# Optimization experiments

Hardware: AMD Instinct MI355X
Metric: run time of the kernel (lower is better)

Reference implementation:

```python
"""One layer of a hybrid decoder trunk with parallel head groups (Hymba-style).

Inputs:
  x : (BATCH, SEQ, D_MODEL) float32 residual stream
  p : (DEPTH, BATCH, SEQ, 256) float32 per-layer input embeddings
  per-layer weights stacked on a leading DEPTH axis.
Output: (BATCH, SEQ, D_MODEL).

Layer i:
  xn   = RMSNorm(h)
  proj = xn @ W_in   (one combined projection, columns partitioned among head groups)
  group A (Gated DeltaNet, 8 heads): short causal conv + SiLU on q/k/v, L2-normed q/k,
         per-head decay g = -exp(A_log) softplus(a + dt_bias), beta = sigmoid(b),
         chunked gated delta rule, gated RMSNorm with SiLU(z)
  group B (MoBA, 8 heads): QK-norm, NoPE, blocks of 256 keys, top-min(3, #past) past blocks
         chosen by q . mean(k_block), plus own block (causal), attention over gathered blocks
  h = h + concat(A, B) @ W_o
  h = h + SwiGLU(RMSNorm(h))
  h = h + sigmoid(RMSNorm(h) @ W_pg) * (p[i] @ W_pp)
"""
import jax, jax.numpy as jnp
from jax import lax
import numpy as np

D_MODEL = 2048
BATCH = 2
SEQ = 16384
DEPTH = 1

PLE_DIM = 256
GDN_HEADS = 8
GDN_DK = 128
GDN_DV = 128
GDN_CONV = 4
GDN_CHUNK = 64
MOBA_HEADS = 8
MOBA_DH = 128
MOBA_BLOCK = 256
MOBA_TOPK = 3
MOBA_Q_BLOCK = 64
D_FF = -(-8 * D_MODEL // (3 * 256)) * 256
RMS_EPS = 1e-6
GDN_QK_W = GDN_HEADS * GDN_DK
GDN_V_W = GDN_HEADS * GDN_DV
MOBA_W = MOBA_HEADS * MOBA_DH
MIX_W = GDN_V_W + MOBA_W
IN_SPLITS = (GDN_QK_W, GDN_QK_W, GDN_V_W, GDN_V_W, GDN_HEADS, GDN_HEADS, MOBA_W, MOBA_W, MOBA_W)
IN_W = sum(IN_SPLITS)
CONV_W = 2 * GDN_QK_W + GDN_V_W


def rms_norm(x, w, eps=RMS_EPS):
    x32 = x.astype(jnp.float32)
    y = x32 * lax.rsqrt(jnp.mean(x32 * x32, axis=-1, keepdims=True) + eps)
    return (y * w.astype(jnp.float32)).astype(x.dtype)


def l2_norm(x, eps=1e-6):
    return x * lax.rsqrt(jnp.sum(x * x, axis=-1, keepdims=True) + eps)


def causal_short_conv(x, w):
    K = w.shape[1]
    T = x.shape[1]
    xp = jnp.pad(x, ((0, 0), (K - 1, 0), (0, 0)))
    out = xp[:, 0:T] * w[:, 0]
    for j in range(1, K):
        out = out + xp[:, j:j + T] * w[:, j]
    return out


def chunk_gated_delta_rule(q, k, v, g, beta):
    B, T, H, Dk = q.shape
    Dv = v.shape[-1]
    C = GDN_CHUNK
    NC = T // C
    to_chunks = lambda t: t.reshape(B, NC, C, H, t.shape[-1]).transpose(0, 3, 1, 2, 4)
    q, k, v = to_chunks(q), to_chunks(k), to_chunks(v)
    g = g.reshape(B, NC, C, H).transpose(0, 3, 1, 2)
    beta = beta.reshape(B, NC, C, H).transpose(0, 3, 1, 2)
    gc = jnp.cumsum(g, axis=-1)
    tril = jnp.tril(jnp.ones((C, C), dtype=bool))
    strict = jnp.tril(jnp.ones((C, C), dtype=bool), -1)
    decay = jnp.exp(jnp.where(tril, gc[..., :, None] - gc[..., None, :], -jnp.inf))
    k_beta = k * beta[..., None]
    v_beta = v * beta[..., None]
    A = jnp.where(strict, jnp.einsum('bhncd,bhnsd->bhncs', k_beta, k) * decay, 0.0)
    eye = jnp.eye(C, dtype=A.dtype)
    Tm = lax.linalg.triangular_solve(eye + A, jnp.broadcast_to(eye, A.shape),
                                     left_side=True, lower=True)
    u = jnp.einsum('bhncs,bhnse->bhnce', Tm, v_beta)
    w = jnp.einsum('bhncs,bhnsd->bhncd', Tm, k_beta * jnp.exp(gc)[..., None])
    qk = jnp.where(tril, jnp.einsum('bhncd,bhnsd->bhncs', q, k) * decay, 0.0)
    g_last = gc[..., -1]
    k_dec = k * jnp.exp(g_last[..., None] - gc)[..., None]
    q_dec = q * jnp.exp(gc)[..., None]
    xs = tuple(jnp.moveaxis(t, 2, 0) for t in (q_dec, k_dec, u, w, qk, g_last))

    def step(S, inp):
        q_c, k_c, u_c, w_c, qk_c, gl = inp
        v_new = u_c - jnp.einsum('bhcd,bhde->bhce', w_c, S)
        o_c = jnp.einsum('bhcd,bhde->bhce', q_c, S) + jnp.einsum('bhcs,bhse->bhce', qk_c, v_new)
        S = S * jnp.exp(gl)[..., None, None] + jnp.einsum('bhcd,bhce->bhde', k_c, v_new)
        return S, o_c

    S0 = jnp.zeros((B, H, Dk, Dv), jnp.float32)
    _, o = lax.scan(step, S0, xs)
    return o.transpose(1, 0, 3, 2, 4).reshape(B, T, H, Dv)


def gated_deltanet(q, k, v, z, b, a, conv_w, A_log, dt_bias, norm_w):
    B, T, _ = q.shape
    dtype = q.dtype
    qkv = jax.nn.silu(causal_short_conv(jnp.concatenate([q, k, v], axis=-1), conv_w))
    q, k, v = jnp.split(qkv, [GDN_QK_W, 2 * GDN_QK_W], axis=-1)
    q = l2_norm(q.reshape(B, T, GDN_HEADS, GDN_DK).astype(jnp.float32)) * (GDN_DK ** -0.5)
    k = l2_norm(k.reshape(B, T, GDN_HEADS, GDN_DK).astype(jnp.float32))
    v = v.reshape(B, T, GDN_HEADS, GDN_DV).astype(jnp.float32)
    beta = jax.nn.sigmoid(b.astype(jnp.float32))
    g = -jnp.exp(A_log.astype(jnp.float32)) * jax.nn.softplus(a.astype(jnp.float32) + dt_bias.astype(jnp.float32))
    o = chunk_gated_delta_rule(q, k, v, g, beta)
    zh = z.reshape(B, T, GDN_HEADS, GDN_DV).astype(jnp.float32)
    o = rms_norm(o, norm_w) * jax.nn.silu(zh)
    return o.reshape(B, T, GDN_V_W).astype(dtype)


def moba_attention(q, k, v, q_gain, k_gain):
    B, T, _ = q.shape
    H, D, BLK, QB = MOBA_HEADS, MOBA_DH, MOBA_BLOCK, MOBA_Q_BLOCK
    heads = lambda t: t.reshape(B, T, H, D)
    q = rms_norm(heads(q), q_gain)
    k = rms_norm(heads(k), k_gain)
    v = heads(v)
    Tp = -(-T // BLK) * BLK
    pad = ((0, 0), (0, Tp - T), (0, 0), (0, 0))
    q, k, v = [jnp.pad(t, pad).transpose(0, 2, 1, 3) for t in (q, k, v)]
    NB = Tp // BLK
    kb = k.reshape(B, H, NB, BLK, D)
    vb = v.reshape(B, H, NB, BLK, D)
    k_mean = jnp.mean(kb.astype(jnp.float32), axis=3)
    q_blk = jnp.arange(Tp) // BLK
    gate = jnp.einsum('bhtd,bhnd->bhtn', q.astype(jnp.float32), k_mean)
    past = jnp.arange(NB)[None, :] < q_blk[:, None]
    gate = jnp.where(past, gate, -jnp.inf)
    n_sel = min(MOBA_TOPK, NB)
    _, sel = lax.top_k(gate, n_sel)
    valid = sel < q_blk[:, None]
    NQ = Tp // QB
    q_s = q.reshape(B, H, NQ, QB, D).transpose(2, 0, 1, 3, 4)
    sel_s = sel.reshape(B, H, NQ, QB, n_sel).transpose(2, 0, 1, 3, 4)
    valid_s = valid.reshape(B, H, NQ, QB, n_sel).transpose(2, 0, 1, 3, 4)
    b_ix = jnp.arange(B)[:, None, None, None]
    h_ix = jnp.arange(H)[None, :, None, None]
    scale = D ** -0.5

    def query_block(args):
        qi, q_c, sel_c, valid_c = args
        q0 = qi * QB
        own = q0 // BLK
        k_own = lax.dynamic_index_in_dim(kb, own, axis=2, keepdims=False)
        v_own = lax.dynamic_index_in_dim(vb, own, axis=2, keepdims=False)
        k_sel = kb[b_ix, h_ix, sel_c]
        v_sel = vb[b_ix, h_ix, sel_c]
        s_sel = jnp.einsum('bhqd,bhqnkd->bhqnk', q_c, k_sel, preferred_element_type=jnp.float32) * scale
        s_sel = jnp.where(valid_c[..., None], s_sel, -jnp.inf).reshape(B, H, QB, n_sel * BLK)
        s_own = jnp.einsum('bhqd,bhkd->bhqk', q_c, k_own, preferred_element_type=jnp.float32) * scale
        causal = (own * BLK + jnp.arange(BLK))[None, :] <= (q0 + jnp.arange(QB))[:, None]
        s_own = jnp.where(causal, s_own, -jnp.inf)
        probs = jax.nn.softmax(jnp.concatenate([s_sel, s_own], axis=-1), axis=-1).astype(v.dtype)
        p_sel = probs[..., :n_sel * BLK].reshape(B, H, QB, n_sel, BLK)
        p_own = probs[..., n_sel * BLK:]
        return (jnp.einsum('bhqnk,bhqnkd->bhqd', p_sel, v_sel)
                + jnp.einsum('bhqk,bhkd->bhqd', p_own, v_own))

    o = lax.map(query_block, (jnp.arange(NQ), q_s, sel_s, valid_s))
    o = o.transpose(1, 0, 3, 2, 4).reshape(B, Tp, H * D)
    return o[:, :T]


def setup_inputs(seed: int = 0) -> dict:
    key = jax.random.key(seed)
    ks = jax.random.split(key, 20)
    f32 = jnp.float32
    nrm = lambda k, shape, s: jax.random.normal(k, shape, f32) * s
    gain = lambda k, shape: 1.0 + 0.02 * jax.random.normal(k, shape, f32)
    dt = jnp.exp(jax.random.uniform(ks[6], (DEPTH, GDN_HEADS), f32, np.log(1e-3), np.log(1e-1)))
    return {
        "x": jax.random.normal(ks[0], (BATCH, SEQ, D_MODEL), f32),
        "p": jax.random.normal(ks[1], (DEPTH, BATCH, SEQ, PLE_DIM), f32),
        "attn_norm": gain(ks[2], (DEPTH, D_MODEL)),
        "w_in": nrm(ks[3], (DEPTH, D_MODEL, IN_W), D_MODEL ** -0.5),
        "conv_w": nrm(ks[4], (DEPTH, CONV_W, GDN_CONV), GDN_CONV ** -0.5),
        "A_log": jnp.log(jax.random.uniform(ks[5], (DEPTH, GDN_HEADS), f32, 1.0, 16.0)),
        "dt_bias": dt + jnp.log(-jnp.expm1(-dt)),
        "gdn_norm": gain(ks[7], (DEPTH, GDN_DV)),
        "q_norm": gain(ks[8], (DEPTH, MOBA_DH)),
        "k_norm": gain(ks[9], (DEPTH, MOBA_DH)),
        "w_o": nrm(ks[10], (DEPTH, MIX_W, D_MODEL), MIX_W ** -0.5),
        "ffn_norm": gain(ks[11], (DEPTH, D_MODEL)),
        "w_gate": nrm(ks[12], (DEPTH, D_MODEL, D_FF), D_MODEL ** -0.5),
        "w_up": nrm(ks[13], (DEPTH, D_MODEL, D_FF), D_MODEL ** -0.5),
        "w_down": nrm(ks[14], (DEPTH, D_FF, D_MODEL), D_FF ** -0.5),
        "ple_norm": gain(ks[15], (DEPTH, D_MODEL)),
        "w_ple_gate": nrm(ks[16], (DEPTH, D_MODEL, D_MODEL), D_MODEL ** -0.5),
        "w_ple_proj": nrm(ks[17], (DEPTH, PLE_DIM, D_MODEL), PLE_DIM ** -0.5),
    }


def reference(x, p, attn_norm, w_in, conv_w, A_log, dt_bias, gdn_norm, q_norm, k_norm,
              w_o, ffn_norm, w_gate, w_up, w_down, ple_norm, w_ple_gate, w_ple_proj):
    h = x
    split_at = list(np.cumsum(IN_SPLITS)[:-1])
    for i in range(DEPTH):
        xn = rms_norm(h, attn_norm[i])
        proj = xn @ w_in[i]
        gq, gk, gv, gz, gb, ga, mq, mk, mv = jnp.split(proj, split_at, axis=-1)
        o_gdn = gated_deltanet(gq, gk, gv, gz, gb, ga, conv_w[i], A_log[i], dt_bias[i], gdn_norm[i])
        o_moba = moba_attention(mq, mk, mv, q_norm[i], k_norm[i])
        h = h + jnp.concatenate([o_gdn, o_moba], axis=-1) @ w_o[i]
        hn = rms_norm(h, ffn_norm[i])
        h = h + (jax.nn.silu(hn @ w_gate[i]) * (hn @ w_up[i])) @ w_down[i]
        gate = jax.nn.sigmoid(rms_norm(h, ple_norm[i]) @ w_ple_gate[i])
        h = h + gate * (p[i] @ w_ple_proj[i])
    return h
```

## Files before the change

### kernel.hip

```cpp
#include <hip/hip_runtime.h>
#include <hip/hip_cooperative_groups.h>
#include <cstdio>
namespace cg = cooperative_groups;

#define LAS __attribute__((address_space(3)))
#define DI __device__ __forceinline__
typedef unsigned short bf16_t;
typedef short bf16x8 __attribute__((ext_vector_type(8)));
typedef float f32x4 __attribute__((ext_vector_type(4)));
typedef float f32x2 __attribute__((ext_vector_type(2)));
typedef unsigned u32x4 __attribute__((ext_vector_type(4)));
typedef unsigned u32x2 __attribute__((ext_vector_type(2)));
typedef __bf16 bfv2 __attribute__((ext_vector_type(2)));

constexpr int DM = 2048, TT = 16384, MT = 32768, NPJ = 7168, FF = 5632, INW = 7184;
constexpr int OFF_GQ = 0, OFF_GK = 1024, OFF_GV = 2048, OFF_GZ = 3072, OFF_MQ = 4096, OFF_MK = 5120, OFF_MV = 6144;
constexpr int LISTN = 516096;
constexpr int NTHREADS = 512;
constexpr int LDS_BYTES = 163840;

constexpr size_t WS_CTL   = 0;
constexpr size_t WS_CNT   = 4096;
constexpr size_t WS_SS1   = 8192;
constexpr size_t WS_SS2   = WS_SS1 + 131072;
// ... 28 lines not shown

DI unsigned pk2(float a, float b) { f32x2 v = {a, b}; bfv2 r = __builtin_convertvector(v, bfv2); return __builtin_bit_cast(unsigned, r); }
DI bf16_t f2bf(float a) { return (bf16_t)(pk2(a, 0.f) & 0xffffu); }
DI float bflo(unsigned w) { return __uint_as_float(w << 16); }
DI float bfhi(unsigned w) { return __uint_as_float(w & 0xffff0000u); }
DI float bf2f(bf16_t v) { return __uint_as_float(((unsigned)v) << 16); }
DI bf16x8 pack8(const f32x4& a, const f32x4& b) { u32x4 w; w.x = pk2(a[0], a[1]); w.y = pk2(a[2], a[3]); w.z = pk2(b[0], b[1]); w.w = pk2(b[2], b[3]); return __builtin_bit_cast(bf16x8, w); }
DI bf16x8 cat8(u32x2 lo, u32x2 hi) { u32x4 w; w.x = lo.x; w.y = lo.y; w.z = hi.x; w.w = hi.y; return __builtin_bit_cast(bf16x8, w); }
DI f32x4 mfma16(bf16x8 a, bf16x8 b, f32x4 c) { return __builtin_amdgcn_mfma_f32_16x16x32_bf16(a, b, c, 0, 0, 0); }
DI int perm4(int d4) { return d4 < 16 ? 2 * d4 : 2 * (d4 - 16) + 4; }
DI float dpp_f(float v, int ctrl_sel) { int x = __float_as_int(v); int r;
    if (ctrl_sel == 0) r = __builtin_amdgcn_mov_dpp(x, 0xB1, 0xf, 0xf, true); else if (ctrl_sel == 1) r = __builtin_amdgcn_mov_dpp(x, 0x4E, 0xf, 0xf, true);
    else if (ctrl_sel == 2) r = __builtin_amdgcn_mov_dpp(x, 0x141, 0xf, 0xf, true); else r = __builtin_amdgcn_mov_dpp(x, 0x140, 0xf, 0xf, true);
    return __int_as_float(r); }
DI float row16_sum(float v) { v += dpp_f(v, 0); v += dpp_f(v, 1); v += dpp_f(v, 2); v += dpp_f(v, 3); return v; }
DI float silu_f(float v) { return v / (1.f + __expf(-v)); }
DI float sigm_f(float v) { return 1.f / (1.f + __expf(-v)); }

DI int opq_tid() { int t = threadIdx.x; asm volatile("" : "+v"(t)); return t; }

namespace pg8 {
constexpr int BM = 256, BK = 64, HALF = 128, HTB = HALF * BK * 2, STAGE_BYTES = 8 * HTB, NXCD = 8, WGM = 8;
DI int lds_byte(int r, int c) { const int st = (r >> 4) * 2 + (c >> 5), rr = r & 15, cc = c & 31, ob = rr * 64 + cc * 2; return st * 1024 + (ob ^ (((ob >> 9) & 1) << 5)); }
DI void stage_rc(int b, int& R, int& C) { const int st = b / 1024, sb = b % 1024, swz = sb ^ (((sb >> 9) & 1) << 5); R = (st >> 1) * 16 + swz / 64; C = (st & 1) * 32 + (swz % 64) / 2; }
DI int perm32(int rho) { const int n = rho >> 4, i = rho & 15; return 8 * (i >> 2) + 4 * n + (i & 3); }
struct Unit { int pm, pn; };
struct Gemm { const bf16_t* A; const bf16_t* Bt; int M, N, K; };
struct StaticOrder {
    int nM, nN, nwg, G, c;
    DI void init(int M, int N, int G_, int c_) { nM = M / BM; nN = N / BM; nwg = nM * nN; G = G_; c = c_; }
    DI bool next(int i, Unit& u) const {
        const long L = (long)i * G + c; if (L >= nwg) return false;
        int wgid = (int)L; { const int q = nwg / NXCD, r = nwg % NXCD, xcd = wgid % NXCD, off = wgid / NXCD; wgid = (xcd < r ? xcd * (q + 1) : r * (q + 1) + (xcd - r) * q) + off; }
        const int nig = WGM * nN, gid = wgid / nig, fm = gid * WGM, gsz = (nM - fm) < WGM ? (nM - fm) : WGM;
        u.pm = fm + ((wgid % nig) % gsz); u.pn = (wgid % nig) / gsz; return true;
    }
};

template <class Epi>
DI void gemm_phase(LAS unsigned char* lds, const Gemm g, const StaticOrder& S, const Epi& E) {
    const int tid = opq_tid(), wid = __builtin_amdgcn_readfirstlane(tid >> 6), lane = tid & 63, wr = wid >> 2, wc = wid & 3, fr = lane & 15, fq = lane >> 4;
    const int K = g.K, nt = K / BK;
    unsigned voffA[2], voffB[2];
#pragma unroll
    for (int i = 0; i < 2; ++i) { int R, C; stage_rc(tid * 16 + i * 8192, R, C); const int Rb = Epi::PERM ? ((R & ~31) + perm32(R & 31)) : R;
        voffA[i] = (unsigned)(R * K + C) * 2u; voffB[i] = (unsigned)(Rb * K + C) * 2u; }
    const size_t kstep = (size_t)(BK * 2);
    const size_t hstep = (size_t)HALF * K * 2;
    const size_t tstep = 2 * hstep;
    const unsigned ldsw = (unsigned)wid * 1024u;
    const int aoff = lds_byte(wr * 64 + fr, fq * 8), boff = lds_byte(wc * 32 + fr, fq * 8);
#define PG8_SA(b, h) (((b) * 2 + (h)) * HTB)
#define PG8_SB(b, h) ((4 + (b) * 2 + (h)) * HTB)
#define PG8_STAGE(bufoff, gbase, voff) do { _Pragma("unroll") for (int _i = 0; _i < 2; ++_i) \
        __builtin_amdgcn_global_load_lds((const unsigned*)((const char*)(gbase) + (voff)[_i]), (LAS unsigned*)(lds + (bufoff) + ldsw + _i * 8192), 16, 0, 0); } while (0)
// ... 6 lines not shown
#define PG8_BAR __builtin_amdgcn_s_barrier()
#define PG8_SCHED __builtin_amdgcn_sched_barrier(0)
    Unit cur, nxt; int ui = 0;
    if (!S.next(0, cur)) return;
    f32x4 acc[2][2][4][2];
#pragma unroll
    for (int a = 0; a < 2; ++a)
#pragma unroll
        for (int b = 0; b < 2; ++b)
#pragma unroll
            for (int m = 0; m < 4; ++m)
#pragma unroll
                for (int n = 0; n < 2; ++n) acc[a][b][m][n] = (f32x4){0.f, 0.f, 0.f, 0.f};
    bf16x8 At[4][2], B0[2][2], B1[2][2];
    const char* cA = (const char*)g.A + (size_t)cur.pm * tstep; const char* cB = (const char*)g.Bt + (size_t)cur.pn * tstep;
    PG8_STAGE(PG8_SB(0, 0), cB, voffB); PG8_STAGE(PG8_SA(0, 0), cA, voffA); PG8_STAGE(PG8_SB(0, 1), cB + hstep, voffB); PG8_STAGE(PG8_SA(0, 1), cA + hstep, voffA);
    if (wr == 1) PG8_BAR;
    PG8_WAIT_V(4); PG8_BAR;
    PG8_STAGE(PG8_SB(1, 0), cB + kstep, voffB); PG8_STAGE(PG8_SA(1, 0), cA + kstep, voffA); PG8_STAGE(PG8_SB(1, 1), cB + hstep + kstep, voffB);
    PG8_WAIT_V(6); PG8_BAR;
    for (;;) {
        const bool has_next = S.next(ui + 1, nxt);
        const char* nA = has_next ? (const char*)g.A + (size_t)nxt.pm * tstep : cA; const char* nB = has_next ? (const char*)g.Bt + (size_t)nxt.pn * tstep : cB;
        for (int t = 0; t < nt; t += 2) {
            const bool last = (t == nt - 2);
            const char* a1 = cA + (size_t)(t + 1) * kstep;
            const char* a2 = last ? nA : cA + (size_t)(t + 2) * kstep; const char* b2 = last ? nB : cB + (size_t)(t + 2) * kstep;
            const char* a3 = a2 + kstep; const char* b3 = b2 + kstep;
            PG8_LDB(B0, 0, 0); PG8_SCHED; PG8_LDA(At, 0, 0); PG8_STAGE(PG8_SA(1, 1), a1 + hstep, voffA);
            PG8_WAIT_L(8); PG8_BAR; PG8_WAIT_L(0); PG8_MMA(0, 0, At, B0); PG8_BAR; PG8_SCHED;
            PG8_LDB(B1, 0, 1); PG8_STAGE(PG8_SB(0, 0), b2, voffB);
            PG8_BAR; PG8_WAIT_L(0); PG8_MMA(0, 1, At, B1); PG8_BAR;
            PG8_LDA(At, 0, 1); PG8_STAGE(PG8_SA(0, 0), a2, voffA);
            PG8_BAR; PG8_WAIT_L(0); PG8_MMA(1, 0, At, B0); PG8_BAR; PG8_SCHED;
            PG8_STAGE(PG8_SB(0, 1), b2 + hstep, voffB);
            PG8_WAIT_V(6); PG8_BAR; PG8_MMA(1, 1, At, B1); PG8_BAR;
            PG8_LDB(B0, 1, 0); PG8_SCHED; PG8_LDA(At, 1, 0); PG8_STAGE(PG8_SA(0, 1), a2 + hstep, voffA);
            PG8_WAIT_L(8); PG8_BAR; PG8_WAIT_L(0); PG8_MMA(0, 0, At, B0); PG8_BAR; PG8_SCHED;
            PG8_LDB(B1, 1, 1); PG8_STAGE(PG8_SB(1, 0), b3, voffB);
            PG8_BAR; PG8_WAIT_L(0); PG8_MMA(0, 1, At, B1); PG8_BAR;
            PG8_LDA(At, 1, 1); PG8_STAGE(PG8_SA(1, 0), a3, voffA);
            PG8_BAR; PG8_WAIT_L(0); PG8_MMA(1, 0, At, B0); PG8_BAR; PG8_SCHED;
            PG8_STAGE(PG8_SB(1, 1), b3 + hstep, voffB);
            PG8_WAIT_V(6); PG8_BAR; PG8_MMA(1, 1, At, B1); PG8_BAR;
        }
        E(acc, cur, wr, wc, fr, fq);
        if (!has_next) break;
#pragma unroll
        for (int a = 0; a < 2; ++a)
#pragma unroll
            for (int b = 0; b < 2; ++b)
#pragma unroll
                for (int m = 0; m < 4; ++m)
#pragma unroll
                    for (int n = 0; n < 2; ++n) acc[a][b][m][n] = (f32x4){0.f, 0.f, 0.f, 0.f};
        cur = nxt; cA = nA; cB = nB; ++ui;
    }
    PG8_WAIT_V(0);
    if (wr == 0) PG8_BAR;
    PG8_BAR;
#undef PG8_SA
#undef PG8_SB
#undef PG8_STAGE
#undef PG8_LDA
#undef PG8_LDB
#undef PG8_MMA
#undef PG8_WAIT_V
#undef PG8_WAIT_L
#undef PG8_BAR
#undef PG8_SCHED
}
}
using pg8::Unit;

struct EpiProj {
    static constexpr bool PERM = true;
    bf16_t* O; bf16_t* halo;
    DI void operator()(const f32x4 (&acc)[2][2][4][2], const Unit& u, int wr, int wc, int fr, int fq) const {
        const int row0 = u.pm * 256 + wr * 64 + fr, col0 = u.pn * 256 + wc * 32 + 8 * fq;
#pragma unroll
        for (int ai = 0; ai < 2; ++ai)
#pragma unroll
            for (int m = 0; m < 4; ++m) { const int row = row0 + ai * 128 + m * 16; bf16_t* rowp = O + (size_t)row * NPJ + col0;
#pragma unroll
                for (int bj = 0; bj < 2; ++bj) { const f32x4 v0 = acc[ai][bj][m][0], v1 = acc[ai][bj][m][1];
                    u32x4 w; w.x = pk2(v0[0], v0[1]); w.y = pk2(v0[2], v0[3]); w.z = pk2(v1[0], v1[1]); w.w = pk2(v1[2], v1[3]);
                    *(u32x4*)(rowp + bj * 128) = w;
                    if (m == 3 && fr >= 13 && u.pn < 12) *(u32x4*)(halo + ((size_t)((row >> 6) + 1) * 3 + (fr - 13)) * 3072 + col0 + bj * 128) = w; } }
    }
};
struct EpiPlainBf16 {
    static constexpr bool PERM = true;
    bf16_t* O; int ldc;
    DI void operator()(const f32x4 (&acc)[2][2][4][2], const Unit& u, int wr, int wc, int fr, int fq) const {
        const int row0 = u.pm * 256 + wr * 64 + fr, col0 = u.pn * 256 + wc * 32 + 8 * fq;
#pragma unroll
        for (int ai = 0; ai < 2; ++ai)
#pragma unroll
            for (int m = 0; m < 4; ++m) { bf16_t* rowp = O + (size_t)(row0 + ai * 128 + m * 16) * ldc + col0;
#pragma unroll
                for (int bj = 0; bj < 2; ++bj) { const f32x4 v0 = acc[ai][bj][m][0], v1 = acc[ai][bj][m][1];
                    u32x4 w; w.x = pk2(v0[0], v0[1]); w.y = pk2(v0[2], v0[3]); w.z = pk2(v1[0], v1[1]); w.w = pk2(v1[2], v1[3]);
                    *(u32x4*)(rowp + bj * 128) = w; } }
    }
};
struct EpiResid {
    static constexpr bool PERM = false;
    const float* base; float* out; bf16_t* hb; float* ss;
    DI void operator()(const f32x4 (&acc)[2][2][4][2], const Unit& u, int wr, int wc, int fr, int fq) const {
        const int row0 = u.pm * 256 + wr * 64 + fr, col0 = u.pn * 256 + wc * 32 + 4 * fq;
#pragma unroll
        for (int ai = 0; ai < 2; ++ai) { f32x4 bs[4][4];
#pragma unroll
            for (int m = 0; m < 4; ++m)
#pragma unroll
                for (int q = 0; q < 4; ++q) bs[m][q] = *(const f32x4*)(base + (size_t)(row0 + ai * 128 + m * 16) * DM + col0 + (q >> 1) * 128 + (q & 1) * 16);
#pragma unroll
            for (int m = 0; m < 4; ++m) { const int row = row0 + ai * 128 + m * 16; const size_t off = (size_t)row * DM + col0; float s = 0.f;
#pragma unroll
                for (int q = 0; q < 4; ++q) { const f32x4 hv = bs[m][q] + acc[ai][q >> 1][m][q & 1];
                        *(f32x4*)(out + off + (q >> 1) * 128 + (q & 1) * 16) = hv; u32x2 w; w.x = pk2(hv[0], hv[1]); w.y = pk2(hv[2], hv[3]);
                        *(u32x2*)(hb + off + (q >> 1) * 128 + (q & 1) * 16) = w; s += (hv[0] * hv[0] + hv[1] * hv[1]) + (hv[2] * hv[2] + hv[3] * hv[3]); }
                s += __shfl_xor(s, 16); s += __shfl_xor(s, 32);
                if (fq == 0) atomicAdd(ss + row, s); }
            asm volatile("" ::: "memory"); }
    }
};
struct EpiAct {
    static constexpr bool PERM = true;
    bf16_t* O; const float* ss;
    DI void operator()(const f32x4 (&acc)[2][2][4][2], const Unit& u, int wr, int wc, int fr, int fq) const {
        const int row0 = u.pm * 256 + wr * 64 + fr, col0 = u.pn * 128 + wc * 32 + 8 * fq;
        float rs[8];
#pragma unroll
        for (int g = 0; g < 8; ++g) rs[g] = ss[row0 + (g >> 2) * 128 + (g & 3) * 16];
#pragma unroll
        for (int ai = 0; ai < 2; ++ai)
#pragma unroll
            for (int m = 0; m < 4; ++m) { const int row = row0 + ai * 128 + m * 16; const float r = rsqrtf(rs[ai * 4 + m] * (1.f / 2048.f) + 1e-6f);
                float a[8];
#pragma unroll
                for (int n = 0; n < 2; ++n)
#pragma unroll
                    for (int j = 0; j < 4; ++j) { const float gv = r * acc[ai][0][m][n][j], uv = r * acc[ai][1][m][n][j]; a[n * 4 + j] = silu_f(gv) * uv; }
                u32x4 w; w.x = pk2(a[0], a[1]); w.y = pk2(a[2], a[3]); w.z = pk2(a[4], a[5]); w.w = pk2(a[6], a[7]);
                *(u32x4*)(O + (size_t)row * FF + col0) = w; }
    }
};
struct EpiOut {
    static constexpr bool PERM = false;
    float* out; const bf16_t* pp; const float* ss;
    DI void operator()(const f32x4 (&acc)[2][2][4][2], const Unit& u, int wr, int wc, int fr, int fq) const {
        const int row0 = u.pm * 256 + wr * 64 + fr, col0 = u.pn * 256 + wc * 32 + 4 * fq;
        float rs[8];
#pragma unroll
        for (int g = 0; g < 8; ++g) rs[g] = ss[row0 + (g >> 2) * 128 + (g & 3) * 16];
#pragma unroll
        for (int ai = 0; ai < 2; ++ai) { f32x4 hv[4][4]; u32x2 pw[4][4];
#pragma unroll
            for (int m = 0; m < 4; ++m)
#pragma unroll
                for (int q = 0; q < 4; ++q) { const size_t o2 = (size_t)(row0 + ai * 128 + m * 16) * DM + col0 + (q >> 1) * 128 + (q & 1) * 16; hv[m][q] = *(const f32x4*)(out + o2); pw[m][q] = *(const u32x2*)(pp + o2); }
#pragma unroll
            for (int m = 0; m < 4; ++m) { const int row = row0 + ai * 128 + m * 16; const size_t off = (size_t)row * DM + col0; const float r = rsqrtf(rs[ai * 4 + m] * (1.f / 2048.f) + 1e-6f);
#pragma unroll
                for (int q = 0; q < 4; ++q) { const f32x4 a = acc[ai][q >> 1][m][q & 1]; f32x4 o;
                        o[0] = hv[m][q][0] + sigm_f(r * a[0]) * bflo(pw[m][q].x); o[1] = hv[m][q][1] + sigm_f(r * a[1]) * bfhi(pw[m][q].x);
                        o[2] = hv[m][q][2] + sigm_f(r * a[2]) * bflo(pw[m][q].y); o[3] = hv[m][q][3] + sigm_f(r * a[3]) * bfhi(pw[m][q].y);
                        *(f32x4*)(out + off + (q >> 1) * 128 + (q & 1) * 16) = o; } }
            asm volatile("" ::: "memory"); }
    }
};

DI void tconv_tile(const float* __restrict__ src, int ld, int c0, int k0, bf16_t* __restrict__ dst, int dK, int n0, const float* __restrict__ nw, LAS float* tl) {
    const int tid = opq_tid();
    f32x4 v[8];
#pragma unroll
    for (int i = 0; i < 8; ++i) v[i] = *(const f32x4*)(src + (size_t)(k0 + (tid >> 4) + 32 * i) * ld + c0 + (tid & 15) * 4);
#pragma unroll
    for (int i = 0; i < 8; ++i) { const int k = (tid >> 4) + 32 * i; const float sc = nw ? nw[k0 + k] : 1.f;
        LAS float* q = tl + k * 65 + (tid & 15) * 4; q[0] = v[i][0] * sc; q[1] = v[i][1] * sc; q[2] = v[i][2] * sc; q[3] = v[i][3] * sc; }
    __syncthreads();
    { const int n = tid >> 3, kq = (tid & 7) * 8;
#pragma unroll
      for (int j = 0; j < 4; ++j) { const int ks = kq + 64 * j; float f[8];
// ... 305 lines not shown
#pragma unroll
    for (int i = 0; i < 4; ++i) uc[i] = un[i];
    G2_LOAD(stA, 1);
    __syncthreads();
    for (int n2 = 0; n2 < 256; n2 += 2) {
#pragma unroll
      for (int hf2 = 0; hf2 < 2; ++hf2) {
        const int n = n2 + hf2; Stage& LDs = hf2 ? stA : stB; Stage& STs = hf2 ? stB : stA;
        const int cur = hf2, t0 = b * TT + n * 64; LAS unsigned char* Bf = lds + cur * G2_BUF;
        { const int n2c = n + 2 < 256 ? n + 2 : 255, n1c = n + 1 < 256 ? n + 1 : 255; G2_LOAD(LDs, n2c); UN_LOAD(n1c); }
        const float egl = egl_n; egl_n = GL[bh * 256 + (n + 1 < 256 ? n + 1 : 255)];
        f32x4 Pm[4], Om[4];
#pragma unroll
        for (int mt = 0; mt < 4; ++mt) { Pm[mt] = (f32x4){0.f, 0.f, 0.f, 0.f}; Om[mt] = (f32x4){0.f, 0.f, 0.f, 0.f}; }
#define SBAR __builtin_amdgcn_sched_barrier(0)
#define LD_X4(dst, base_, mp_, hf_) do { const int o0_ = (16 * (2 * (mp_)) + fr) * 288 + (64 * (hf_) + 8 * fq) * 2; \
        dst[0] = *(const LAS bf16x8*)(Bf + base_ + o0_); dst[1] = *(const LAS bf16x8*)(Bf + base_ + o0_ + 4608); \
        dst[2] = *(const LAS bf16x8*)(Bf + base_ + o0_ + 64); dst[3] = *(const LAS bf16x8*)(Bf + base_ + o0_ + 4608 + 64); } while (0)
#define MM_X4(src, A0_, A1_) do { A0_ = mfma16(src[0], sb0, A0_); A1_ = mfma16(src[1], sb0, A1_); A0_ = mfma16(src[2], sb1, A0_); A1_ = mfma16(src[3], sb1, A1_); } while (0)
#define LD_PAIR(dst, base_, p_) do { const int o0_ = (16 * (2 * (p_)) + fr) * 160 + (8 * fq) * 2; \
        dst[0] = *(const LAS bf16x8*)(Bf + base_ + o0_); dst[1] = *(const LAS bf16x8*)(Bf + base_ + o0_ + 2560); \
        dst[2] = *(const LAS bf16x8*)(Bf + base_ + o0_ + 64); dst[3] = *(const LAS bf16x8*)(Bf + base_ + o0_ + 2560 + 64); } while (0)
#define MM_PAIR(src, A0_, A1_) do { A0_ = mfma16(src[0], Vb[0], A0_); A1_ = mfma16(src[1], Vb[0], A1_); A0_ = mfma16(src[2], Vb[1], A0_); A1_ = mfma16(src[3], Vb[1], A1_); } while (0)
        bf16x8 fa[4], fb[4];
        LD_X4(fa, G2_W, 0, 0);
        { const bf16x8 sb0 = pack8(S[0], S[1]), sb1 = pack8(S[2], S[3]);
          LD_X4(fb, G2_W, 1, 0); SBAR; MM_X4(fa, Pm[0], Pm[1]); SBAR;
          LD_X4(fa, G2_W, 0, 1); SBAR; MM_X4(fb, Pm[2], Pm[3]); SBAR; }
        { const bf16x8 sb0 = pack8(S[4], S[5]), sb1 = pack8(S[6], S[7]);
          LD_X4(fb, G2_W, 1, 1); SBAR; MM_X4(fa, Pm[0], Pm[1]); SBAR;
          LD_X4(fa, G2_Q, 0, 0); SBAR; MM_X4(fb, Pm[2], Pm[3]); SBAR; }
        f32x4 vn[4];
#pragma unroll
        for (int mt = 0; mt < 4; ++mt) { vn[mt][0] = bflo(uc[mt].x) - Pm[mt][0]; vn[mt][1] = bfhi(uc[mt].x) - Pm[mt][1]; vn[mt][2] = bflo(uc[mt].y) - Pm[mt][2]; vn[mt][3] = bfhi(uc[mt].y) - Pm[mt][3]; }
        bf16x8 Vb[2];
#pragma unroll
        for (int k2 = 0; k2 < 2; ++k2) Vb[k2] = pack8(vn[2 * k2], vn[2 * k2 + 1]);
        { const bf16x8 sb0 = pack8(S[0], S[1]), sb1 = pack8(S[2], S[3]);
          LD_X4(fb, G2_Q, 1, 0); SBAR; MM_X4(fa, Om[0], Om[1]); SBAR;
          LD_X4(fa, G2_Q, 0, 1); SBAR; MM_X4(fb, Om[2], Om[3]); SBAR; }
        { const bf16x8 sb0 = pack8(S[4], S[5]), sb1 = pack8(S[6], S[7]);
          LD_X4(fb, G2_Q, 1, 1); SBAR; MM_X4(fa, Om[0], Om[1]); SBAR;
          LD_PAIR(fa, G2_QK, 0); SBAR; MM_X4(fb, Om[2], Om[3]); SBAR; }
#pragma unroll
        for (int dt = 0; dt < 8; ++dt) S[dt] = S[dt] * egl;
        SBAR;
        LD_PAIR(fb, G2_QK, 1); SBAR; MM_PAIR(fa, Om[0], Om[1]); SBAR;
        LD_PAIR(fa, G2_KD, 0); SBAR; MM_PAIR(fb, Om[2], Om[3]); SBAR;
        LD_PAIR(fb, G2_KD, 1); SBAR; MM_PAIR(fa, S[0], S[1]); SBAR;
        LD_PAIR(fa, G2_KD, 2); SBAR; MM_PAIR(fb, S[2], S[3]); SBAR;
        LD_PAIR(fb, G2_KD, 3); SBAR; MM_PAIR(fa, S[4], S[5]); SBAR;
        MM_PAIR(fb, S[6], S[7]); SBAR;
#undef LD_X4
#undef MM_X4
#undef LD_PAIR
#undef MM_PAIR
#undef SBAR
        { G2_STORE(STs, cur ^ 1);
#pragma unroll
            for (int i = 0; i < 4; ++i) uc[i] = un[i]; }
        { LAS bf16_t* OTW = (LAS bf16_t*)(lds + G2_RED + w * 2048);
#pragma unroll
          for (int mt = 0; mt < 4; ++mt)
#pragma unroll
            for (int j = 0; j < 4; ++j) OTW[(16 * mt + 4 * fq + j) * 16 + fr] = f2bf(Om[mt][j]);
#pragma unroll
          for (int i = 0; i < 2; ++i) { const int row = (lane >> 1) + 32 * i, hv = lane & 1;
              bf16_t* mp_ = mix + (size_t)(t0 + row) * DM + h * 128 + 16 * w + 8 * hv; const u32x4 ov_ = *(const LAS u32x4*)(OTW + row * 16 + hv * 8);
              asm volatile("global_store_dwordx4 %0, %1, off" :: "v"(mp_), "v"(ov_) : "memory"); } }
        __syncthreads();
      }
// ... 135 lines not shown
                o[0] += ww * bflo(raw.x); o[1] += ww * bfhi(raw.x); o[2] += ww * bflo(raw.y); o[3] += ww * bfhi(raw.y); o[4] += ww * bflo(raw.z); o[5] += ww * bfhi(raw.z); o[6] += ww * bflo(raw.w); o[7] += ww * bfhi(raw.w); } }
        u32x4 wv; wv.x = pk2(o[0], o[1]); wv.y = pk2(o[2], o[3]); wv.z = pk2(o[4], o[5]); wv.w = pk2(o[6], o[7]);
        *(u32x4*)(mix + (size_t)(b * TT + t) * DM + 1024 + h * 128 + sg * 8) = wv; }
}

__global__ void __launch_bounds__(NTHREADS) hybrid_fwd(Params P) {
    extern __shared__ __attribute__((aligned(16))) unsigned char smem[];
    LAS unsigned char* lds = (LAS unsigned char*)smem;
    cg::grid_group grid = cg::this_grid();
    unsigned char* ws = P.ws; const int G = gridDim.x, bx = blockIdx.x;
    bf16_t* R0 = (bf16_t*)(ws + WS_R0); bf16_t* R1 = (bf16_t*)(ws + WS_R1); bf16_t* R2 = (bf16_t*)(ws + WS_R2);
    float* ss1 = (float*)(ws + WS_SS1); float* ss2 = (float*)(ws + WS_SS2);

    phase_prep(P, lds);
    grid.sync();
    { pg8::Gemm g{R0, (const bf16_t*)(ws + WS_WIN), MT, NPJ, DM}; pg8::StaticOrder S; S.init(MT, NPJ, G, bx); EpiProj E{R1, (bf16_t*)(ws + WS_HALO)}; pg8::gemm_phase(lds, g, S, E); }
    phase_ba(P);
    grid.sync();
    phase_gdn_prep(P, lds);
    phase_moba_prep(P, lds);
    grid.sync();
    phase_moba_select(P, lds);
    grid.sync();
    if (bx < 16) phase_gdn_scan(P, lds, bx);
    phase_moba_attn(P, lds);
    if (bx >= 16) phase_wconv_late(P, lds, bx - 16, G - 16);
    grid.sync();
    phase_moba_combine(P);
    grid.sync();
    { pg8::Gemm g{R2, (const bf16_t*)(ws + WS_WO), MT, DM, DM}; pg8::StaticOrder S; S.init(MT, DM, G, bx); EpiResid E{P.x, P.out, R0, ss1}; pg8::gemm_phase(lds, g, S, E); }
    grid.sync();
    { pg8::Gemm g{R0, (const bf16_t*)(ws + WS_WGU), MT, 2 * FF, DM}; pg8::StaticOrder S; S.init(MT, 2 * FF, G, bx); EpiAct E{R1, ss1}; pg8::gemm_phase(lds, g, S, E); }
    grid.sync();
    { pg8::Gemm g{(const bf16_t*)(ws + WS_PB), (const bf16_t*)(ws + WS_WPP), MT, DM, 256}; pg8::StaticOrder S; S.init(MT, DM, G, bx); EpiPlainBf16 E{R0, DM}; pg8::gemm_phase(lds, g, S, E); }
    { pg8::Gemm g{R1, (const bf16_t*)(ws + WS_WDN), MT, DM, FF}; pg8::StaticOrder S; S.init(MT, DM, G, bx); EpiResid E{P.out, P.out, R2, ss2}; pg8::gemm_phase(lds, g, S, E); }
    grid.sync();
    { pg8::Gemm g{R2, (const bf16_t*)(ws + WS_WPG), MT, DM, DM}; pg8::StaticOrder S; S.init(MT, DM, G, bx); EpiOut E{P.out, R0, ss2}; pg8::gemm_phase(lds, g, S, E); }
}

extern "C" void kernel_launch(void* const* d_in, const int* in_sizes, int n_in, void* d_out, int out_size, void* d_ws, size_t ws_size, hipStream_t stream) {
    static int grid_blocks = 0;
    if (!grid_blocks) {
        int dev = 0, cus = 0, per_cu = 0;
        hipGetDevice(&dev);
        hipDeviceGetAttribute(&cus, hipDeviceAttributeMultiprocessorCount, dev);
        hipFuncSetAttribute((const void*)hybrid_fwd, hipFuncAttributeMaxDynamicSharedMemorySize, LDS_BYTES);
        hipOccupancyMaxActiveBlocksPerMultiprocessor(&per_cu, (const void*)hybrid_fwd, NTHREADS, LDS_BYTES);
        if (per_cu < 1) per_cu = 1;
        grid_blocks = cus * per_cu;
        if (ws_size < WS_END) fprintf(stderr, "kernel_launch: workspace too small: %zu < %zu\n", ws_size, (size_t)WS_END);
    }
    Params p{};
// ... 10 lines not shown
```

Before: 5.320 ms.

## Add alternate GEMM pipeline variant, aligned epilogue barriers, and restructure GDN scan MFMAs

Templates the persistent GEMM on a scheduler and two flags. SP2 selects a new inner-loop schedule that loads both B halves up front and issues fewer, larger MMA groups. ALIGN_EPI moves the wave-pair barrier around the epilogue. It also switches sigmoid/SiLU to the hardware reciprocal, restructures the EpiOut loads per row to lower register pressure, and reorders the GDN scan MFMA sequence to use four independent accumulators per K-step. These are several separate scheduling tweaks aimed at better latency hiding and fewer stalls, at the cost of more template complexity and possible timing-sensitive hazards in the barrier choreography.

```diff
diff --git a/kernel.hip b/kernel.hip
--- a/kernel.hip
+++ b/kernel.hip
@@ -66,8 +66,8 @@
     else if (ctrl_sel == 2) r = __builtin_amdgcn_mov_dpp(x, 0x141, 0xf, 0xf, true); else r = __builtin_amdgcn_mov_dpp(x, 0x140, 0xf, 0xf, true);
     return __int_as_float(r); }
 DI float row16_sum(float v) { v += dpp_f(v, 0); v += dpp_f(v, 1); v += dpp_f(v, 2); v += dpp_f(v, 3); return v; }
-DI float silu_f(float v) { return v / (1.f + __expf(-v)); }
-DI float sigm_f(float v) { return 1.f / (1.f + __expf(-v)); }
+DI float silu_f(float v) { return v * __builtin_amdgcn_rcpf(1.f + __expf(-v)); }
+DI float sigm_f(float v) { return __builtin_amdgcn_rcpf(1.f + __expf(-v)); }
 
 DI int opq_tid() { int t = threadIdx.x; asm volatile("" : "+v"(t)); return t; }
 
@@ -87,10 +87,12 @@
         const int nig = WGM * nN, gid = wgid / nig, fm = gid * WGM, gsz = (nM - fm) < WGM ? (nM - fm) : WGM;
         u.pm = fm + ((wgid % nig) % gsz); u.pn = (wgid % nig) / gsz; return true;
     }
+    DI void a_ready(const Unit&) const {}
+    DI void done(const Unit&) const {}
 };
 
-template <class Epi>
-DI void gemm_phase(LAS unsigned char* lds, const Gemm g, const StaticOrder& S, const Epi& E) {
+template <class Epi, class Sched, bool ALIGN_EPI = false, bool SP2 = false>
+DI void gemm_phase(LAS unsigned char* lds, const Gemm g, const Sched& S, const Epi& E) {
     const int tid = opq_tid(), wid = __builtin_amdgcn_readfirstlane(tid >> 6), lane = tid & 63, wr = wid >> 2, wc = wid & 3, fr = lane & 15, fq = lane >> 4;
     const int K = g.K, nt = K / BK;
     unsigned voffA[2], voffB[2];
@@ -127,11 +129,20 @@
                 for (int n = 0; n < 2; ++n) acc[a][b][m][n] = (f32x4){0.f, 0.f, 0.f, 0.f};
     bf16x8 At[4][2], B0[2][2], B1[2][2];
     const char* cA = (const char*)g.A + (size_t)cur.pm * tstep; const char* cB = (const char*)g.Bt + (size_t)cur.pn * tstep;
-    PG8_STAGE(PG8_SB(0, 0), cB, voffB); PG8_STAGE(PG8_SA(0, 0), cA, voffA); PG8_STAGE(PG8_SB(0, 1), cB + hstep, voffB); PG8_STAGE(PG8_SA(0, 1), cA + hstep, voffA);
-    if (wr == 1) PG8_BAR;
-    PG8_WAIT_V(4); PG8_BAR;
-    PG8_STAGE(PG8_SB(1, 0), cB + kstep, voffB); PG8_STAGE(PG8_SA(1, 0), cA + kstep, voffA); PG8_STAGE(PG8_SB(1, 1), cB + hstep + kstep, voffB);
-    PG8_WAIT_V(6); PG8_BAR;
+    S.a_ready(cur);
+    if constexpr (SP2) {
+        PG8_STAGE(PG8_SB(0, 0), cB, voffB); PG8_STAGE(PG8_SB(0, 1), cB + hstep, voffB); PG8_STAGE(PG8_SA(0, 0), cA, voffA); PG8_STAGE(PG8_SA(0, 1), cA + hstep, voffA);
+        if (wr == 1) PG8_BAR;
+        PG8_WAIT_V(2); PG8_BAR;
+        PG8_STAGE(PG8_SB(1, 0), cB + kstep, voffB); PG8_STAGE(PG8_SA(1, 0), cA + kstep, voffA); PG8_STAGE(PG8_SB(1, 1), cB + hstep + kstep, voffB);
+        PG8_WAIT_V(6); PG8_BAR;
+    } else {
+        PG8_STAGE(PG8_SB(0, 0), cB, voffB); PG8_STAGE(PG8_SA(0, 0), cA, voffA); PG8_STAGE(PG8_SB(0, 1), cB + hstep, voffB); PG8_STAGE(PG8_SA(0, 1), cA + hstep, voffA);
+        if (wr == 1) PG8_BAR;
+        PG8_WAIT_V(4); PG8_BAR;
+        PG8_STAGE(PG8_SB(1, 0), cB + kstep, voffB); PG8_STAGE(PG8_SA(1, 0), cA + kstep, voffA); PG8_STAGE(PG8_SB(1, 1), cB + hstep + kstep, voffB);
+        PG8_WAIT_V(6); PG8_BAR;
+    }
     for (;;) {
         const bool has_next = S.next(ui + 1, nxt);
         const char* nA = has_next ? (const char*)g.A + (size_t)nxt.pm * tstep : cA; const char* nB = has_next ? (const char*)g.Bt + (size_t)nxt.pn * tstep : cB;
@@ -140,6 +151,17 @@
             const char* a1 = cA + (size_t)(t + 1) * kstep;
             const char* a2 = last ? nA : cA + (size_t)(t + 2) * kstep; const char* b2 = last ? nB : cB + (size_t)(t + 2) * kstep;
             const char* a3 = a2 + kstep; const char* b3 = b2 + kstep;
+            if (last && has_next) S.a_ready(nxt);
+            if constexpr (SP2) {
+            PG8_LDB(B0, 0, 0); PG8_LDB(B1, 0, 1); PG8_SCHED; PG8_LDA(At, 0, 0); PG8_STAGE(PG8_SA(1, 1), a1 + hstep, voffA);
+            PG8_WAIT_V(8); PG8_WAIT_L(0); PG8_BAR; PG8_MMA(0, 0, At, B0); PG8_MMA(0, 1, At, B1); PG8_BAR; PG8_SCHED;
+            PG8_LDA(At, 0, 1); PG8_STAGE(PG8_SB(0, 0), b2, voffB); PG8_STAGE(PG8_SB(0, 1), b2 + hstep, voffB); PG8_STAGE(PG8_SA(0, 0), a2, voffA);
+            PG8_WAIT_V(8); PG8_WAIT_L(0); PG8_BAR; PG8_MMA(1, 0, At, B0); PG8_MMA(1, 1, At, B1); PG8_BAR; PG8_SCHED;
+            PG8_LDB(B0, 1, 0); PG8_LDB(B1, 1, 1); PG8_SCHED; PG8_LDA(At, 1, 0); PG8_STAGE(PG8_SA(0, 1), a2 + hstep, voffA);
+            PG8_WAIT_V(8); PG8_WAIT_L(0); PG8_BAR; PG8_MMA(0, 0, At, B0); PG8_MMA(0, 1, At, B1); PG8_BAR; PG8_SCHED;
+            PG8_LDA(At, 1, 1); PG8_STAGE(PG8_SB(1, 0), b3, voffB); PG8_STAGE(PG8_SB(1, 1), b3 + hstep, voffB); PG8_STAGE(PG8_SA(1, 0), a3, voffA);
+            PG8_WAIT_V(8); PG8_WAIT_L(0); PG8_BAR; PG8_MMA(1, 0, At, B0); PG8_MMA(1, 1, At, B1); PG8_BAR; PG8_SCHED;
+            } else {
             PG8_LDB(B0, 0, 0); PG8_SCHED; PG8_LDA(At, 0, 0); PG8_STAGE(PG8_SA(1, 1), a1 + hstep, voffA);
             PG8_WAIT_L(8); PG8_BAR; PG8_WAIT_L(0); PG8_MMA(0, 0, At, B0); PG8_BAR; PG8_SCHED;
             PG8_LDB(B1, 0, 1); PG8_STAGE(PG8_SB(0, 0), b2, voffB);
@@ -156,8 +178,10 @@
             PG8_BAR; PG8_WAIT_L(0); PG8_MMA(1, 0, At, B0); PG8_BAR; PG8_SCHED;
             PG8_STAGE(PG8_SB(1, 1), b3 + hstep, voffB);
             PG8_WAIT_V(6); PG8_BAR; PG8_MMA(1, 1, At, B1); PG8_BAR;
+            }
         }
-        E(acc, cur, wr, wc, fr, fq);
+        if constexpr (ALIGN_EPI) { if (wr == 0) PG8_BAR; }
+        if constexpr (!Epi::AFTER_DRAIN) { E(acc, cur, wr, wc, fr, fq); S.done(cur); }
         if (!has_next) break;
 #pragma unroll
         for (int a = 0; a < 2; ++a)
@@ -168,10 +192,12 @@
 #pragma unroll
                     for (int n = 0; n < 2; ++n) acc[a][b][m][n] = (f32x4){0.f, 0.f, 0.f, 0.f};
         cur = nxt; cA = nA; cB = nB; ++ui;
+        if constexpr (ALIGN_EPI) { if (wr == 1) PG8_BAR; }
     }
     PG8_WAIT_V(0);
-    if (wr == 0) PG8_BAR;
+    if constexpr (!ALIGN_EPI) { if (wr == 0) PG8_BAR; }
     PG8_BAR;
+    if constexpr (Epi::AFTER_DRAIN) { E.fused(acc, cur, wr, wc, fr, fq, lds, wid, lane); S.done(cur); }
 #undef PG8_SA
 #undef PG8_SB
 #undef PG8_STAGE
@@ -187,7 +213,7 @@
 using pg8::Unit;
 
 struct EpiProj {
-    static constexpr bool PERM = true;
+    static constexpr bool PERM = true, AFTER_DRAIN = false;
     bf16_t* O; bf16_t* halo;
     DI void operator()(const f32x4 (&acc)[2][2][4][2], const Unit& u, int wr, int wc, int fr, int fq) const {
         const int row0 = u.pm * 256 + wr * 64 + fr, col0 = u.pn * 256 + wc * 32 + 8 * fq;
@@ -203,7 +229,7 @@
     }
 };
 struct EpiPlainBf16 {
-    static constexpr bool PERM = true;
+    static constexpr bool PERM = true, AFTER_DRAIN = false;
     bf16_t* O; int ldc;
     DI void operator()(const f32x4 (&acc)[2][2][4][2], const Unit& u, int wr, int wc, int fr, int fq) const {
         const int row0 = u.pm * 256 + wr * 64 + fr, col0 = u.pn * 256 + wc * 32 + 8 * fq;
@@ -218,7 +244,7 @@
     }
 };
 struct EpiResid {
-    static constexpr bool PERM = false;
+    static constexpr bool PERM = false, AFTER_DRAIN = false;
     const float* base; float* out; bf16_t* hb; float* ss;
     DI void operator()(const f32x4 (&acc)[2][2][4][2], const Unit& u, int wr, int wc, int fr, int fq) const {
         const int row0 = u.pm * 256 + wr * 64 + fr, col0 = u.pn * 256 + wc * 32 + 4 * fq;
@@ -240,7 +266,7 @@
     }
 };
 struct EpiAct {
-    static constexpr bool PERM = true;
+    static constexpr bool PERM = true, AFTER_DRAIN = false;
     bf16_t* O; const float* ss;
     DI void operator()(const f32x4 (&acc)[2][2][4][2], const Unit& u, int wr, int wc, int fr, int fq) const {
         const int row0 = u.pm * 256 + wr * 64 + fr, col0 = u.pn * 128 + wc * 32 + 8 * fq;
@@ -261,7 +287,7 @@
     }
 };
 struct EpiOut {
-    static constexpr bool PERM = false;
+    static constexpr bool PERM = false, AFTER_DRAIN = false;
     float* out; const bf16_t* pp; const float* ss;
     DI void operator()(const f32x4 (&acc)[2][2][4][2], const Unit& u, int wr, int wc, int fr, int fq) const {
         const int row0 = u.pm * 256 + wr * 64 + fr, col0 = u.pn * 256 + wc * 32 + 4 * fq;
@@ -269,19 +295,18 @@
 #pragma unroll
         for (int g = 0; g < 8; ++g) rs[g] = ss[row0 + (g >> 2) * 128 + (g & 3) * 16];
 #pragma unroll
-        for (int ai = 0; ai < 2; ++ai) { f32x4 hv[4][4]; u32x2 pw[4][4];
-#pragma unroll
-            for (int m = 0; m < 4; ++m)
-#pragma unroll
-                for (int q = 0; q < 4; ++q) { const size_t o2 = (size_t)(row0 + ai * 128 + m * 16) * DM + col0 + (q >> 1) * 128 + (q & 1) * 16; hv[m][q] = *(const f32x4*)(out + o2); pw[m][q] = *(const u32x2*)(pp + o2); }
+        for (int ai = 0; ai < 2; ++ai)
 #pragma unroll
             for (int m = 0; m < 4; ++m) { const int row = row0 + ai * 128 + m * 16; const size_t off = (size_t)row * DM + col0; const float r = rsqrtf(rs[ai * 4 + m] * (1.f / 2048.f) + 1e-6f);
+                f32x4 hv[4]; u32x2 pw[4];
+#pragma unroll
+                for (int q = 0; q < 4; ++q) { hv[q] = *(const f32x4*)(out + off + (q >> 1) * 128 + (q & 1) * 16); pw[q] = *(const u32x2*)(pp + off + (q >> 1) * 128 + (q & 1) * 16); }
 #pragma unroll
                 for (int q = 0; q < 4; ++q) { const f32x4 a = acc[ai][q >> 1][m][q & 1]; f32x4 o;
-                        o[0] = hv[m][q][0] + sigm_f(r * a[0]) * bflo(pw[m][q].x); o[1] = hv[m][q][1] + sigm_f(r * a[1]) * bfhi(pw[m][q].x);
-                        o[2] = hv[m][q][2] + sigm_f(r * a[2]) * bflo(pw[m][q].y); o[3] = hv[m][q][3] + sigm_f(r * a[3]) * bfhi(pw[m][q].y);
-                        *(f32x4*)(out + off + (q >> 1) * 128 + (q & 1) * 16) = o; } }
-            asm volatile("" ::: "memory"); }
+                        o[0] = hv[q][0] + sigm_f(r * a[0]) * bflo(pw[q].x); o[1] = hv[q][1] + sigm_f(r * a[1]) * bfhi(pw[q].x);
+                        o[2] = hv[q][2] + sigm_f(r * a[2]) * bflo(pw[q].y); o[3] = hv[q][3] + sigm_f(r * a[3]) * bfhi(pw[q].y);
+                        *(f32x4*)(out + off + (q >> 1) * 128 + (q & 1) * 16) = o; }
+                asm volatile("" ::: "memory"); }
     }
 };
 
@@ -617,47 +642,44 @@
 #pragma unroll
         for (int mt = 0; mt < 4; ++mt) { Pm[mt] = (f32x4){0.f, 0.f, 0.f, 0.f}; Om[mt] = (f32x4){0.f, 0.f, 0.f, 0.f}; }
 #define SBAR __builtin_amdgcn_sched_barrier(0)
-#define LD_X4(dst, base_, mp_, hf_) do { const int o0_ = (16 * (2 * (mp_)) + fr) * 288 + (64 * (hf_) + 8 * fq) * 2; \
+#define LD_K4(dst, base_, ks_) do { const int o0_ = fr * 288 + (32 * (ks_) + 8 * fq) * 2; \
         dst[0] = *(const LAS bf16x8*)(Bf + base_ + o0_); dst[1] = *(const LAS bf16x8*)(Bf + base_ + o0_ + 4608); \
-        dst[2] = *(const LAS bf16x8*)(Bf + base_ + o0_ + 64); dst[3] = *(const LAS bf16x8*)(Bf + base_ + o0_ + 4608 + 64); } while (0)
-#define MM_X4(src, A0_, A1_) do { A0_ = mfma16(src[0], sb0, A0_); A1_ = mfma16(src[1], sb0, A1_); A0_ = mfma16(src[2], sb1, A0_); A1_ = mfma16(src[3], sb1, A1_); } while (0)
-#define LD_PAIR(dst, base_, p_) do { const int o0_ = (16 * (2 * (p_)) + fr) * 160 + (8 * fq) * 2; \
+        dst[2] = *(const LAS bf16x8*)(Bf + base_ + o0_ + 9216); dst[3] = *(const LAS bf16x8*)(Bf + base_ + o0_ + 13824); } while (0)
+#define MM_K4(src, sb_, A_) do { A_[0] = mfma16(src[0], sb_, A_[0]); A_[1] = mfma16(src[1], sb_, A_[1]); A_[2] = mfma16(src[2], sb_, A_[2]); A_[3] = mfma16(src[3], sb_, A_[3]); } while (0)
+#define LD_R4(dst, base_, r0_, k2_) do { const int o0_ = (16 * (r0_) + fr) * 160 + (32 * (k2_) + 8 * fq) * 2; \
         dst[0] = *(const LAS bf16x8*)(Bf + base_ + o0_); dst[1] = *(const LAS bf16x8*)(Bf + base_ + o0_ + 2560); \
-        dst[2] = *(const LAS bf16x8*)(Bf + base_ + o0_ + 64); dst[3] = *(const LAS bf16x8*)(Bf + base_ + o0_ + 2560 + 64); } while (0)
-#define MM_PAIR(src, A0_, A1_) do { A0_ = mfma16(src[0], Vb[0], A0_); A1_ = mfma16(src[1], Vb[0], A1_); A0_ = mfma16(src[2], Vb[1], A0_); A1_ = mfma16(src[3], Vb[1], A1_); } while (0)
+        dst[2] = *(const LAS bf16x8*)(Bf + base_ + o0_ + 5120); dst[3] = *(const LAS bf16x8*)(Bf + base_ + o0_ + 7680); } while (0)
+#define MM_R4(src, vb_, A0_, A1_, A2_, A3_) do { A0_ = mfma16(src[0], vb_, A0_); A1_ = mfma16(src[1], vb_, A1_); A2_ = mfma16(src[2], vb_, A2_); A3_ = mfma16(src[3], vb_, A3_); } while (0)
         bf16x8 fa[4], fb[4];
-        LD_X4(fa, G2_W, 0, 0);
-        { const bf16x8 sb0 = pack8(S[0], S[1]), sb1 = pack8(S[2], S[3]);
-          LD_X4(fb, G2_W, 1, 0); SBAR; MM_X4(fa, Pm[0], Pm[1]); SBAR;
-          LD_X4(fa, G2_W, 0, 1); SBAR; MM_X4(fb, Pm[2], Pm[3]); SBAR; }
-        { const bf16x8 sb0 = pack8(S[4], S[5]), sb1 = pack8(S[6], S[7]);
-          LD_X4(fb, G2_W, 1, 1); SBAR; MM_X4(fa, Pm[0], Pm[1]); SBAR;
-          LD_X4(fa, G2_Q, 0, 0); SBAR; MM_X4(fb, Pm[2], Pm[3]); SBAR; }
+        LD_K4(fa, G2_W, 0);
+        const bf16x8 sb0 = pack8(S[0], S[1]), sb1 = pack8(S[2], S[3]), sb2 = pack8(S[4], S[5]), sb3 = pack8(S[6], S[7]);
+        LD_K4(fb, G2_W, 1); SBAR; MM_K4(fa, sb0, Pm); SBAR;
+        LD_K4(fa, G2_W, 2); SBAR; MM_K4(fb, sb1, Pm); SBAR;
+        LD_K4(fb, G2_W, 3); SBAR; MM_K4(fa, sb2, Pm); SBAR;
+        LD_K4(fa, G2_Q, 0); SBAR; MM_K4(fb, sb3, Pm); SBAR;
         f32x4 vn[4];
 #pragma unroll
         for (int mt = 0; mt < 4; ++mt) { vn[mt][0] = bflo(uc[mt].x) - Pm[mt][0]; vn[mt][1] = bfhi(uc[mt].x) - Pm[mt][1]; vn[mt][2] = bflo(uc[mt].y) - Pm[mt][2]; vn[mt][3] = bfhi(uc[mt].y) - Pm[mt][3]; }
         bf16x8 Vb[2];
 #pragma unroll
         for (int k2 = 0; k2 < 2; ++k2) Vb[k2] = pack8(vn[2 * k2], vn[2 * k2 + 1]);
-        { const bf16x8 sb0 = pack8(S[0], S[1]), sb1 = pack8(S[2], S[3]);
-          LD_X4(fb, G2_Q, 1, 0); SBAR; MM_X4(fa, Om[0], Om[1]); SBAR;
-          LD_X4(fa, G2_Q, 0, 1); SBAR; MM_X4(fb, Om[2], Om[3]); SBAR; }
-        { const bf16x8 sb0 = pack8(S[4], S[5]), sb1 = pack8(S[6], S[7]);
-          LD_X4(fb, G2_Q, 1, 1); SBAR; MM_X4(fa, Om[0], Om[1]); SBAR;
-          LD_PAIR(fa, G2_QK, 0); SBAR; MM_X4(fb, Om[2], Om[3]); SBAR; }
+        LD_K4(fb, G2_Q, 1); SBAR; MM_K4(fa, sb0, Om); SBAR;
+        LD_K4(fa, G2_Q, 2); SBAR; MM_K4(fb, sb1, Om); SBAR;
+        LD_K4(fb, G2_Q, 3); SBAR; MM_K4(fa, sb2, Om); SBAR;
+        LD_R4(fa, G2_QK, 0, 0); SBAR; MM_K4(fb, sb3, Om); SBAR;
 #pragma unroll
         for (int dt = 0; dt < 8; ++dt) S[dt] = S[dt] * egl;
         SBAR;
-        LD_PAIR(fb, G2_QK, 1); SBAR; MM_PAIR(fa, Om[0], Om[1]); SBAR;
-        LD_PAIR(fa, G2_KD, 0); SBAR; MM_PAIR(fb, Om[2], Om[3]); SBAR;
-        LD_PAIR(fb, G2_KD, 1); SBAR; MM_PAIR(fa, S[0], S[1]); SBAR;
-        LD_PAIR(fa, G2_KD, 2); SBAR; MM_PAIR(fb, S[2], S[3]); SBAR;
-        LD_PAIR(fb, G2_KD, 3); SBAR; MM_PAIR(fa, S[4], S[5]); SBAR;
-        MM_PAIR(fb, S[6], S[7]); SBAR;
-#undef LD_X4
-#undef MM_X4
-#undef LD_PAIR
-#undef MM_PAIR
+        LD_R4(fb, G2_QK, 0, 1); SBAR; MM_R4(fa, Vb[0], Om[0], Om[1], Om[2], Om[3]); SBAR;
+        LD_R4(fa, G2_KD, 0, 0); SBAR; MM_R4(fb, Vb[1], Om[0], Om[1], Om[2], Om[3]); SBAR;
+        LD_R4(fb, G2_KD, 0, 1); SBAR; MM_R4(fa, Vb[0], S[0], S[1], S[2], S[3]); SBAR;
+        LD_R4(fa, G2_KD, 4, 0); SBAR; MM_R4(fb, Vb[1], S[0], S[1], S[2], S[3]); SBAR;
+        LD_R4(fb, G2_KD, 4, 1); SBAR; MM_R4(fa, Vb[0], S[4], S[5], S[6], S[7]); SBAR;
+        MM_R4(fb, Vb[1], S[4], S[5], S[6], S[7]); SBAR;
+#undef LD_K4
+#undef MM_K4
+#undef LD_R4
+#undef MM_R4
 #undef SBAR
         { G2_STORE(STs, cur ^ 1);
 #pragma unroll
@@ -823,7 +845,7 @@
 
     phase_prep(P, lds);
     grid.sync();
-    { pg8::Gemm g{R0, (const bf16_t*)(ws + WS_WIN), MT, NPJ, DM}; pg8::StaticOrder S; S.init(MT, NPJ, G, bx); EpiProj E{R1, (bf16_t*)(ws + WS_HALO)}; pg8::gemm_phase(lds, g, S, E); }
+    { pg8::Gemm g{R0, (const bf16_t*)(ws + WS_WIN), MT, NPJ, DM}; pg8::StaticOrder S; S.init(MT, NPJ, G, bx); EpiProj E{R1, (bf16_t*)(ws + WS_HALO)}; pg8::gemm_phase<decltype(E), pg8::StaticOrder, true, true>(lds, g, S, E); }
     phase_ba(P);
     grid.sync();
     phase_gdn_prep(P, lds);
@@ -837,14 +859,14 @@
     grid.sync();
     phase_moba_combine(P);
     grid.sync();
-    { pg8::Gemm g{R2, (const bf16_t*)(ws + WS_WO), MT, DM, DM}; pg8::StaticOrder S; S.init(MT, DM, G, bx); EpiResid E{P.x, P.out, R0, ss1}; pg8::gemm_phase(lds, g, S, E); }
+    { pg8::Gemm g{R2, (const bf16_t*)(ws + WS_WO), MT, DM, DM}; pg8::StaticOrder S; S.init(MT, DM, G, bx); EpiResid E{P.x, P.out, R0, ss1}; pg8::gemm_phase<decltype(E), pg8::StaticOrder, true, false>(lds, g, S, E); }
     grid.sync();
-    { pg8::Gemm g{R0, (const bf16_t*)(ws + WS_WGU), MT, 2 * FF, DM}; pg8::StaticOrder S; S.init(MT, 2 * FF, G, bx); EpiAct E{R1, ss1}; pg8::gemm_phase(lds, g, S, E); }
+    { pg8::Gemm g{R0, (const bf16_t*)(ws + WS_WGU), MT, 2 * FF, DM}; pg8::StaticOrder S; S.init(MT, 2 * FF, G, bx); EpiAct E{R1, ss1}; pg8::gemm_phase<decltype(E), pg8::StaticOrder, true, true>(lds, g, S, E); }
     grid.sync();
-    { pg8::Gemm g{(const bf16_t*)(ws + WS_PB), (const bf16_t*)(ws + WS_WPP), MT, DM, 256}; pg8::StaticOrder S; S.init(MT, DM, G, bx); EpiPlainBf16 E{R0, DM}; pg8::gemm_phase(lds, g, S, E); }
-    { pg8::Gemm g{R1, (const bf16_t*)(ws + WS_WDN), MT, DM, FF}; pg8::StaticOrder S; S.init(MT, DM, G, bx); EpiResid E{P.out, P.out, R2, ss2}; pg8::gemm_phase(lds, g, S, E); }
+    { pg8::Gemm g{(const bf16_t*)(ws + WS_PB), (const bf16_t*)(ws + WS_WPP), MT, DM, 256}; pg8::StaticOrder S; S.init(MT, DM, G, bx); EpiPlainBf16 E{R0, DM}; pg8::gemm_phase<decltype(E), pg8::StaticOrder, true, false>(lds, g, S, E); }
+    { pg8::Gemm g{R1, (const bf16_t*)(ws + WS_WDN), MT, DM, FF}; pg8::StaticOrder S; S.init(MT, DM, G, bx); EpiResid E{P.out, P.out, R2, ss2}; pg8::gemm_phase<decltype(E), pg8::StaticOrder, true, false>(lds, g, S, E); }
     grid.sync();
-    { pg8::Gemm g{R2, (const bf16_t*)(ws + WS_WPG), MT, DM, DM}; pg8::StaticOrder S; S.init(MT, DM, G, bx); EpiOut E{P.out, R0, ss2}; pg8::gemm_phase(lds, g, S, E); }
+    { pg8::Gemm g{R2, (const bf16_t*)(ws + WS_WPG), MT, DM, DM}; pg8::StaticOrder S; S.init(MT, DM, G, bx); EpiOut E{P.out, R0, ss2}; pg8::gemm_phase<decltype(E), pg8::StaticOrder, true, false>(lds, g, S, E); }
 }
 
 extern "C" void kernel_launch(void* const* d_in, const int* in_sizes, int n_in, void* d_out, int out_size, void* d_ws, size_t ws_size, hipStream_t stream) {
```

Result: faster. 5.181 ms (-2.6%).
